# Kernel optimization log

Hardware: AMD Instinct MI355X
Metric: run time of the kernel (lower is better)

Reference implementation:

```python
import math
import jax, jax.numpy as jnp
from jax import lax
import numpy as np

D_MODEL = 1024
BATCH = 2
SEQ = 16384
DEPTH = 4

N_MEM = 256
EPS = 1e-5
N_EVEN = (DEPTH + 1) // 2
N_ODD = DEPTH // 2

SSD_HEADS = 16
SSD_HEAD_DIM = 64
SSD_INNER = SSD_HEADS * SSD_HEAD_DIM
SSD_GROUPS = 2
SSD_STATE = 64
SSD_CONV = 4
SSD_CHUNK = 128
SSD_XBC = SSD_INNER + 2 * SSD_GROUPS * SSD_STATE

GLA_HEADS = 4
GLA_KEY = D_MODEL // 2
GLA_VAL = D_MODEL
GLA_HK = GLA_KEY // GLA_HEADS
GLA_HV = GLA_VAL // GLA_HEADS
GLA_RANK = 16
GLA_TAU = 16.0
GLA_CHUNK = 64

IN_SPLITS = (SSD_INNER, SSD_XBC, SSD_HEADS, GLA_KEY, GLA_KEY, GLA_VAL, GLA_RANK, GLA_VAL)
IN_WIDTH = sum(IN_SPLITS)
MIX_WIDTH = SSD_INNER + GLA_VAL

DIFF_HEADS = 8
DIFF_HEAD_DIM = 64
DIFF_V_DIM = 2 * DIFF_HEAD_DIM
DIFF_QK = DIFF_HEADS * 2 * DIFF_HEAD_DIM
DIFF_QKV = 2 * DIFF_QK + DIFF_HEADS * DIFF_V_DIM
Q_BLOCK = 128

X_HEADS = 4
X_HEAD_DIM = D_MODEL // X_HEADS

D_FF = 4 * D_MODEL


def rmsnorm(x, w):
    xf = x.astype(jnp.float32)
    y = xf * lax.rsqrt(jnp.mean(xf * xf, axis=-1, keepdims=True) + EPS)
    return (y * w.astype(jnp.float32)).astype(x.dtype)


def causal_dwconv(x, w, b):
    k = w.shape[0]
    y = lax.conv_general_dilated(
        x, w[:, None, :].astype(x.dtype), window_strides=(1,), padding=[(k - 1, 0)],
        dimension_numbers=("NWC", "WIO", "NWC"), feature_group_count=x.shape[-1])
    return y + b.astype(x.dtype)


def to_chunks(t, size):
    b, l = t.shape[:2]
    return jnp.moveaxis(t.reshape(b, l // size, size, *t.shape[2:]), 1, 0)


def from_chunks(t):
    nc, b, q = t.shape[:3]
    return jnp.moveaxis(t, 0, 1).reshape(b, nc * q, *t.shape[3:])


def ssd_chunked(x, dt, a, bmat, cmat):
    f32 = jnp.float32
    b, l, h, p = x.shape
    g, n = bmat.shape[2:]
    e = h // g
    xdt = (x.astype(f32) * dt.astype(f32)[..., None]).reshape(b, l, g, e, p)
    loga = (dt.astype(f32) * a.astype(f32)).reshape(b, l, g, e)
    mask = jnp.tril(jnp.ones((SSD_CHUNK, SSD_CHUNK), dtype=bool))[None, :, :, None, None]

    def step(state, inp):
        xc, ac, bc, cc = inp
        cum = jnp.cumsum(ac, axis=1)
        seg = cum[:, :, None] - cum[:, None, :]
        decay = jnp.exp(jnp.where(mask, seg, -jnp.inf))
        scores = jnp.einsum("bqgn,bsgn->bqsg", cc, bc)
        y = jnp.einsum("bqsg,bqsge,bsgep->bqgep", scores, decay, xc)
        y = y + jnp.einsum("bqgn,bgepn->bqgep", cc, state) * jnp.exp(cum)[..., None]
        last = cum[:, -1]
        wts = jnp.exp(last[:, None] - cum)
        state = state * jnp.exp(last)[..., None, None] + jnp.einsum("bsge,bsgep,bsgn->bgepn", wts, xc, bc)
        return state, y

    state0 = jnp.zeros((b, g, e, p, n), f32)
    inputs = (to_chunks(xdt, SSD_CHUNK), to_chunks(loga, SSD_CHUNK),
              to_chunks(bmat.astype(f32), SSD_CHUNK), to_chunks(cmat.astype(f32), SSD_CHUNK))
    _, ys = lax.scan(step, state0, inputs)
    return from_chunks(ys).reshape(b, l, h, p).astype(x.dtype)


def gla_chunked(q, k, v, logg):
    f32 = jnp.float32
    b, l, h, dk = q.shape
    dv = v.shape[-1]
    mask = jnp.tril(jnp.ones((GLA_CHUNK, GLA_CHUNK), dtype=bool))[None, :, :, None, None]

    def step(s_state, inp):
        qc, kc, vc, gc = inp
        cum = jnp.cumsum(gc, axis=1)
        seg = cum[:, :, None] - cum[:, None, :]
        decay = jnp.exp(jnp.where(mask, seg, -jnp.inf))
        scores = jnp.einsum("bqhk,bshk,bqshk->bqsh", qc, kc, decay)
        o = jnp.einsum("bqsh,bshv->bqhv", scores, vc)
        o = o + jnp.einsum("bqhk,bhkv->bqhv", qc * jnp.exp(cum), s_state)
        last = cum[:, -1]
        s_state = s_state * jnp.exp(last)[..., None] + jnp.einsum(
            "bshk,bshv->bhkv", kc * jnp.exp(last[:, None] - cum), vc)
        return s_state, o

    s0 = jnp.zeros((b, h, dk, dv), f32)
    inputs = tuple(to_chunks(t.astype(f32), GLA_CHUNK) for t in (q, k, v, logg))
    _, os_ = lax.scan(step, s0, inputs)
    return from_chunks(os_).astype(v.dtype)


def ssd_gla_mixer(h, w_in, conv_w, conv_b, dt_bias, a_log, d_skip, ssd_norm, gla_w2, gla_b, gla_norm, w_out):
    b, l, _ = h.shape
    proj = h @ w_in
    z, xbc, dt, q, k, v, glr, r = jnp.split(proj, list(np.cumsum(IN_SPLITS)[:-1]), axis=-1)

    xbc = jax.nn.silu(causal_dwconv(xbc, conv_w, conv_b))
    xs, bm, cm = jnp.split(xbc, [SSD_INNER, SSD_INNER + SSD_GROUPS * SSD_STATE], axis=-1)
    xs = xs.reshape(b, l, SSD_HEADS, SSD_HEAD_DIM)
    bm = bm.reshape(b, l, SSD_GROUPS, SSD_STATE)
    cm = cm.reshape(b, l, SSD_GROUPS, SSD_STATE)
    dt = jax.nn.softplus((dt + dt_bias).astype(jnp.float32))
    a = -jnp.exp(a_log.astype(jnp.float32))
    y = ssd_chunked(xs, dt, a, bm, cm) + d_skip[:, None] * xs
    y = y.reshape(b, l, SSD_INNER) * jax.nn.silu(z)
    y = rmsnorm(y.reshape(b, l, SSD_GROUPS, SSD_INNER // SSD_GROUPS),
                ssd_norm.reshape(SSD_GROUPS, SSD_INNER // SSD_GROUPS)).reshape(b, l, SSD_INNER)

    q = q.reshape(b, l, GLA_HEADS, GLA_HK) * (GLA_HK ** -0.5)
    k = k.reshape(b, l, GLA_HEADS, GLA_HK)
    v = v.reshape(b, l, GLA_HEADS, GLA_HV)
    logg = jax.nn.log_sigmoid((glr @ gla_w2 + gla_b).astype(jnp.float32)) / GLA_TAU
    logg = logg.reshape(b, l, GLA_HEADS, GLA_HK)
    o = gla_chunked(q, k, v, logg)
    o = rmsnorm(o, gla_norm).reshape(b, l, GLA_VAL) * jax.nn.silu(r)

    return jnp.concatenate([y, o], axis=-1) @ w_out


def alibi_slopes(n):
    start = 2.0 ** (-8.0 / n)
    return np.array([start ** (i + 1) for i in range(n)], dtype=np.float32)


def diff_attention(h, w_qkv, lam_q1, lam_k1, lam_q2, lam_k2, subln, w_o, lambda_init):
    f32 = jnp.float32
    b, l, _ = h.shape
    qkv = h @ w_qkv
    q, k, v = jnp.split(qkv, [DIFF_QK, 2 * DIFF_QK], axis=-1)
    q = q.reshape(b, l, DIFF_HEADS, 2, DIFF_HEAD_DIM) * (DIFF_HEAD_DIM ** -0.5)
    k = k.reshape(b, l, DIFF_HEADS, 2, DIFF_HEAD_DIM)
    v = v.reshape(b, l, DIFF_HEADS, DIFF_V_DIM)
    lam = (jnp.exp(jnp.sum(lam_q1.astype(f32) * lam_k1.astype(f32)))
           - jnp.exp(jnp.sum(lam_q2.astype(f32) * lam_k2.astype(f32))) + lambda_init)
    slopes = jnp.asarray(alibi_slopes(DIFF_HEADS))[:, None, None]
    nb = l // Q_BLOCK
    qb = jnp.moveaxis(q.reshape(b, nb, Q_BLOCK, DIFF_HEADS, 2, DIFF_HEAD_DIM), 1, 0)
    kpos = jnp.arange(l)

    def block(args):
        qblk, i = args
        qpos = i * Q_BLOCK + jnp.arange(Q_BLOCK)
        dist = (qpos[:, None] - kpos[None, :]).astype(f32)
        bias = jnp.where(dist >= 0, -slopes * dist, -jnp.inf)
        s = jnp.einsum("bqhmd,bkhmd->bhmqk", qblk, k).astype(f32) + bias[None, :, None]
        p = jax.nn.softmax(s, axis=-1)
        attn = p[:, :, 0] - lam * p[:, :, 1]
        return jnp.einsum("bhqk,bkhv->bqhv", attn.astype(v.dtype), v)

    o = from_chunks(lax.map(block, (qb, jnp.arange(nb))))
    o = rmsnorm(o, subln) * (1.0 - lambda_init)
    return o.reshape(b, l, DIFF_HEADS * DIFF_V_DIM) @ w_o


def cross_attention(h, mem_n, wq, wkv, wo):
    b, l, _ = h.shape
    m = mem_n.shape[1]
    q = (h @ wq).reshape(b, l, X_HEADS, X_HEAD_DIM)
    k, v = jnp.split(mem_n @ wkv, 2, axis=-1)
    k = k.reshape(b, m, X_HEADS, X_HEAD_DIM)
    v = v.reshape(b, m, X_HEADS, X_HEAD_DIM)
    s = jnp.einsum("bqhd,bmhd->bhqm", q, k).astype(jnp.float32) * (X_HEAD_DIM ** -0.5)
    p = jax.nn.softmax(s, axis=-1)
    o = jnp.einsum("bhqm,bmhd->bqhd", p.astype(v.dtype), v)
    return o.reshape(b, l, D_MODEL) @ wo


def sq_relu_mlp(h, w1, w2):
    return jnp.square(jax.nn.relu(h @ w1)) @ w2


def setup_inputs(seed: int = 0) -> dict:
    key = jax.random.key(seed)
    ks = iter(jax.random.split(key, 40))

    def nrm(shape, scale):
        return jax.random.normal(next(ks), shape, jnp.float32) * scale

    def gain(shape):
        return 1.0 + nrm(shape, 0.02)

    x = nrm((BATCH, SEQ, D_MODEL), 1.0)
    mem = nrm((BATCH, N_MEM, D_MODEL), 1.0)
    ev_norm = gain((N_EVEN, D_MODEL))
    ev_w_in = nrm((N_EVEN, D_MODEL, IN_WIDTH), D_MODEL ** -0.5)
    ev_conv_w = nrm((N_EVEN, SSD_CONV, SSD_XBC), SSD_CONV ** -0.5)
    ev_conv_b = nrm((N_EVEN, SSD_XBC), 0.01)
    dt0 = jnp.exp(jax.random.uniform(next(ks), (N_EVEN, SSD_HEADS), jnp.float32,
                                     minval=math.log(1e-3), maxval=math.log(1e-1)))
    ev_dt_bias = dt0 + jnp.log(-jnp.expm1(-dt0))
    ev_a_log = jnp.log(jax.random.uniform(next(ks), (N_EVEN, SSD_HEADS), jnp.float32, minval=1.0, maxval=16.0))
    ev_d_skip = gain((N_EVEN, SSD_HEADS))
    ev_ssd_norm = gain((N_EVEN, SSD_INNER))
    ev_gla_w2 = nrm((N_EVEN, GLA_RANK, GLA_KEY), GLA_RANK ** -0.5)
    ev_gla_b = nrm((N_EVEN, GLA_KEY), 0.1)
    ev_gla_norm = gain((N_EVEN, GLA_HV))
    ev_w_out = nrm((N_EVEN, MIX_WIDTH, D_MODEL), MIX_WIDTH ** -0.5)
    od_norm = gain((N_ODD, D_MODEL))
    od_w_qkv = nrm((N_ODD, D_MODEL, DIFF_QKV), D_MODEL ** -0.5)
    od_lam_q1 = nrm((N_ODD, DIFF_HEAD_DIM), 0.1)
    od_lam_k1 = nrm((N_ODD, DIFF_HEAD_DIM), 0.1)
    od_lam_q2 = nrm((N_ODD, DIFF_HEAD_DIM), 0.1)
    od_lam_k2 = nrm((N_ODD, DIFF_HEAD_DIM), 0.1)
    od_subln = gain((N_ODD, DIFF_V_DIM))
    od_w_o = nrm((N_ODD, DIFF_HEADS * DIFF_V_DIM, D_MODEL), (DIFF_HEADS * DIFF_V_DIM) ** -0.5)
    xa_norm = gain((DEPTH, D_MODEL))
    xa_mem_norm = gain((DEPTH, D_MODEL))
    xa_wq = nrm((DEPTH, D_MODEL, D_MODEL), D_MODEL ** -0.5)
    xa_wkv = nrm((DEPTH, D_MODEL, 2 * D_MODEL), D_MODEL ** -0.5)
    xa_wo = nrm((DEPTH, D_MODEL, D_MODEL), D_MODEL ** -0.5)
    mlp_norm = gain((DEPTH, D_MODEL))
    mlp_w1 = nrm((DEPTH, D_MODEL, D_FF), D_MODEL ** -0.5)
# ... rest of the reference not shown
```

## Files before the change

### kernel.hip

```cpp
#include <hip/hip_runtime.h>
#include <hip/hip_cooperative_groups.h>
#include <cstdio>
#include <cstdint>
#include <cmath>
namespace cg = cooperative_groups;

namespace pg8 {
#define PG8_LAS __attribute__((address_space(3)))
typedef unsigned short bf16_t;
typedef short bf16x8 __attribute__((ext_vector_type(8)));
typedef float f32x4 __attribute__((ext_vector_type(4)));
typedef unsigned u32x4 __attribute__((ext_vector_type(4)));
constexpr int BM = 256, BK = 64, HALF = 128, HTB = HALF * BK * 2, STAGE_BYTES = 8 * HTB, NXCD = 8, WGM = 8;

__host__ __device__ __forceinline__ int lds_byte(int r, int c) { const int st = (r >> 4) * 2 + (c >> 5), rr = r & 15, cc = c & 31, ob = rr * 64 + cc * 2; return st * 1024 + (ob ^ (((ob >> 9) & 1) << 5)); }
__host__ __device__ __forceinline__ void stage_rc(int b, int& R, int& C) { const int st = b / 1024, sb = b % 1024, swz = sb ^ (((sb >> 9) & 1) << 5); R = (st >> 1) * 16 + swz / 64; C = (st & 1) * 32 + (swz % 64) / 2; }
__host__ __device__ __forceinline__ int perm32(int rho) { const int n = rho >> 4, i = rho & 15; return 8 * (i >> 2) + 4 * n + (i & 3); }

struct Unit { int pm, pn; };
struct Gemm { const bf16_t* A; const bf16_t* Bt; int M, N, K, lda, ldb; long a_pn, b_pn, b_b; int pm_per_b; };

struct StaticOrder {
    int nM, nN, nwg, G, c;
    __host__ __device__ void init(int M, int N, int G_, int c_) { nM = M / BM; nN = N / BM; nwg = nM * nN; G = G_; c = c_; }
// ... 1 lines not shown
        const long L = (long)i * G + c; if (L >= nwg) return false;
        int wgid = (int)L; { const int q = nwg / NXCD, r = nwg % NXCD, xcd = wgid % NXCD, off = wgid / NXCD; wgid = (xcd < r ? xcd * (q + 1) : r * (q + 1) + (xcd - r) * q) + off; }
        const int nig = WGM * nN, gid = wgid / nig, fm = gid * WGM, gsz = (nM - fm) < WGM ? (nM - fm) : WGM;
        u.pm = fm + ((wgid % nig) % gsz); u.pn = (wgid % nig) / gsz; return true;
    }
    __device__ __forceinline__ void ptrs(const Unit& u, const Gemm& g, const char*& a, const char*& b) const {
        a = (const char*)(g.A + (size_t)u.pm * BM * g.lda + (size_t)u.pn * g.a_pn);
        b = (const char*)(g.Bt + (size_t)u.pn * g.b_pn + (size_t)(u.pm / g.pm_per_b) * g.b_b);
    }
    __device__ __forceinline__ void a_ready(const Unit&) const {}
    __device__ __forceinline__ void done(const Unit&) const {}
};

__device__ __forceinline__ unsigned cvt_pk_bf16(float lo, float hi) { unsigned r; asm volatile("v_cvt_pk_bf16_f32 %0, %1, %2" : "=v"(r) : "v"(lo), "v"(hi)); return r; }

struct EpiU {
    static constexpr bool PERM = true, AFTER_DRAIN = false;
    int mode;
    bf16_t* O; int ldc; int act; int scale_cols; float scale;
    float* small_out; int small_pn;
    const float* base; const bf16_t* baseb; bf16_t* outb;
    __device__ __forceinline__ void operator()(const f32x4 (&acc)[2][2][4][2], const Unit& u, int wr, int wc, int fr, int fq) const {
        const int row0 = u.pm * BM + wr * 64 + fr; const int col0 = u.pn * BM + wc * 32 + 8 * fq;
        if (mode == 0) {
            if (small_out && u.pn == small_pn) {
                if (wc == 0) {
#pragma unroll
                    for (int ai = 0; ai < 2; ++ai)
#pragma unroll
                        for (int m = 0; m < 4; ++m) { float* p = small_out + (size_t)(row0 + ai * HALF + m * 16) * 32 + 8 * fq; *(f32x4*)p = acc[ai][0][m][0]; *(f32x4*)(p + 4) = acc[ai][0][m][1]; }
                }
                return;
            }
#pragma unroll
            for (int ai = 0; ai < 2; ++ai)
#pragma unroll
                for (int m = 0; m < 4; ++m) { bf16_t* rowp = O + (size_t)(row0 + ai * HALF + m * 16) * ldc + col0;
#pragma unroll
                    for (int bj = 0; bj < 2; ++bj) { f32x4 v0 = acc[ai][bj][m][0], v1 = acc[ai][bj][m][1];
                        if (act == 1) {
#pragma unroll
                            for (int e = 0; e < 4; ++e) { float t0 = fmaxf(v0[e], 0.f), t1 = fmaxf(v1[e], 0.f); v0[e] = t0 * t0; v1[e] = t1 * t1; } }
                        const float sc = (col0 + bj * HALF < scale_cols) ? scale : 1.f;
                        v0 = v0 * sc; v1 = v1 * sc; u32x4 w; w.x = cvt_pk_bf16(v0[0], v0[1]); w.y = cvt_pk_bf16(v0[2], v0[3]); w.z = cvt_pk_bf16(v1[0], v1[1]); w.w = cvt_pk_bf16(v1[2], v1[3]);
                        *(u32x4*)(rowp + bj * HALF) = w; } }
        } else {
#pragma unroll
            for (int ai = 0; ai < 2; ++ai)
#pragma unroll
                for (int m = 0; m < 4; ++m) { const size_t off = (size_t)(row0 + ai * HALF + m * 16) * ldc + col0;
#pragma unroll
                    for (int bj = 0; bj < 2; ++bj) { f32x4 b0, b1;
                        if (baseb) { const u32x4 wv = *(const u32x4*)(baseb + off + bj * HALF);
                            b0 = (f32x4){__builtin_bit_cast(float, wv.x << 16), __builtin_bit_cast(float, wv.x & 0xffff0000u), __builtin_bit_cast(float, wv.y << 16), __builtin_bit_cast(float, wv.y & 0xffff0000u)};
                            b1 = (f32x4){__builtin_bit_cast(float, wv.z << 16), __builtin_bit_cast(float, wv.z & 0xffff0000u), __builtin_bit_cast(float, wv.w << 16), __builtin_bit_cast(float, wv.w & 0xffff0000u)}; }
                        else { const float* bp = base + off + bj * HALF; b0 = *(const f32x4*)bp; b1 = *(const f32x4*)(bp + 4); }
                        const f32x4 x0 = b0 + acc[ai][bj][m][0], x1 = b1 + acc[ai][bj][m][1];
                        u32x4 w; w.x = cvt_pk_bf16(x0[0], x0[1]); w.y = cvt_pk_bf16(x0[2], x0[3]); w.z = cvt_pk_bf16(x1[0], x1[1]); w.w = cvt_pk_bf16(x1[2], x1[3]);
                        *(u32x4*)(outb + off + bj * HALF) = w; } }
        }
    }
};

template <class Epi, class Sched, bool ALIGN_EPI = false, bool SP2 = false>
__device__ __forceinline__ void gemm_phase(PG8_LAS unsigned char* lds, const Gemm g, const Sched& S, const Epi& E, const int tid) {
    const int wid = __builtin_amdgcn_readfirstlane(tid >> 6), lane = tid & 63, wr = wid >> 2, wc = wid & 3, fr = lane & 15, fq = lane >> 4;
    const int K = g.K, nt = K / BK;
    unsigned voffA[2], voffB[2];
#pragma unroll
    for (int i = 0; i < 2; ++i) { int R, C; stage_rc(tid * 16 + i * 8192, R, C); const int Rb = Epi::PERM ? ((R & ~31) + perm32(R & 31)) : R;
        voffA[i] = (unsigned)(R * g.lda + C) * 2u; voffB[i] = (unsigned)(Rb * g.ldb + C) * 2u; }
    const size_t kstep = (size_t)(BK * 2);
    const size_t hstepA = (size_t)HALF * g.lda * 2, hstepB = (size_t)HALF * g.ldb * 2;
    const unsigned ldsw = (unsigned)wid * 1024u;
// ... 134 lines not shown
DI unsigned pk2(float lo, float hi) { f32x2_t v = {lo, hi}; bf16x2_t b = __builtin_convertvector(v, bf16x2_t); return __builtin_bit_cast(unsigned, b); }
DI float bf2f(unsigned h) { return __builtin_bit_cast(float, h << 16); }
DI float bflo(unsigned w) { return __builtin_bit_cast(float, w << 16); }
DI float bfhi(unsigned w) { return __builtin_bit_cast(float, w & 0xffff0000u); }
DI float wave_sum(float v) {
#pragma unroll
    for (int o = 1; o < 64; o <<= 1) v += __shfl_xor(v, o);
    return v;
}
DI float wave_max(float v) {
#pragma unroll
    for (int o = 1; o < 64; o <<= 1) v = fmaxf(v, __shfl_xor(v, o));
    return v;
}
DI float siluf(float x) { return x * __builtin_amdgcn_rcpf(1.f + __builtin_amdgcn_exp2f(-1.4426950408889634f * x)); }
DI float softplusf(float x) { return x > 20.f ? x : log1pf(__expf(x)); }
DI bf16x8 lds16(ldsp p, int off) { return *(LAS bf16x8*)(p + off); }
DI s16x4 lds8(ldsp p, int off) { return *(LAS s16x4*)(p + off); }
DI bf16x8 cat8(s16x4 a, s16x4 b) { return __builtin_shufflevector(a, b, 0, 1, 2, 3, 4, 5, 6, 7); }
DI f32x4 mfma16(bf16x8 a, bf16x8 b, f32x4 c) { return __builtin_amdgcn_mfma_f32_16x16x32_bf16(a, b, c, 0, 0, 0); }
DI f32x16 mfma32(bf16x8 a, bf16x8 b, f32x16 c) { return __builtin_amdgcn_mfma_f32_32x32x16_bf16(a, b, c, 0, 0, 0); }
DI int crow(int r, int hi) { return (r & 3) + 8 * (r >> 2) + 4 * hi; }
DI float max3f(float a, float b, float c) { float r; asm("v_max3_f32 %0, %1, %2, %3" : "=v"(r) : "v"(a), "v"(b), "v"(c)); return r; }
#define LDS_FENCE() asm volatile("s_waitcnt lgkmcnt(0)" ::: "memory")

DI void rms_rows_bf16(const float* x, const float* w, bf16* out, int nrows, int gw, int NGW, int lane) {
    for (int m = 2 * gw; m < nrows; m += 2 * NGW) {
        const f32x4* xr0 = (const f32x4*)(x + (size_t)m * D_) + lane; const f32x4* xr1 = xr0 + D_ / 4;
        f32x4 v0[4], v1[4]; float s0 = 0.f, s1 = 0.f;
#pragma unroll
        for (int j = 0; j < 4; ++j) { v0[j] = xr0[64 * j]; v1[j] = xr1[64 * j]; }
// ... 25 lines not shown
            v[8] = bflo(rb[u].x); v[9] = bfhi(rb[u].x); v[10] = bflo(rb[u].y); v[11] = bfhi(rb[u].y); v[12] = bflo(rb[u].z); v[13] = bfhi(rb[u].z); v[14] = bflo(rb[u].w); v[15] = bfhi(rb[u].w);
            float s = 0.f;
#pragma unroll
            for (int i = 0; i < 16; ++i) s += v[i] * v[i];
            const float r = rsqrtf(wave_sum(s) * (1.f / D_) + EPS_);
#pragma unroll
            for (int i = 0; i < 16; ++i) v[i] = v[i] * r * wv[i >> 2][i & 3];
            if (TO_F32) { f32x4* o = (f32x4*)(outf + (size_t)(m + u) * D_ + lane * 16);
#pragma unroll
                for (int j = 0; j < 4; ++j) o[j] = (f32x4){v[4 * j], v[4 * j + 1], v[4 * j + 2], v[4 * j + 3]}; }
            else { u32x4 a, b; a.x = pk2(v[0], v[1]); a.y = pk2(v[2], v[3]); a.z = pk2(v[4], v[5]); a.w = pk2(v[6], v[7]); b.x = pk2(v[8], v[9]); b.y = pk2(v[10], v[11]); b.z = pk2(v[12], v[13]); b.w = pk2(v[14], v[15]);
                u32x4* o = (u32x4*)(outb + (size_t)(m + u) * D_ + lane * 16); o[0] = a; o[1] = b; }
        }
    }
}
DI void rms_rows_f32_inplace(float* x, const float* w, int nrows, int gw, int NGW, int lane) {
    for (int m = gw; m < nrows; m += NGW) {
        f32x4* xr = (f32x4*)(x + (size_t)m * D_) + lane;
        f32x4 v[4]; float s = 0.f;
#pragma unroll
        for (int j = 0; j < 4; ++j) { v[j] = xr[64 * j]; s += (v[j].x * v[j].x + v[j].y * v[j].y) + (v[j].z * v[j].z + v[j].w * v[j].w); }
        const float rstd = rsqrtf(wave_sum(s) * (1.f / D_) + EPS_);
#pragma unroll
        for (int j = 0; j < 4; ++j) { const f32x4 wv = ((const f32x4*)w)[lane + 64 * j]; xr[64 * j] = v[j] * rstd * wv; }
    }
}

DI int map_plain(int d, int off) { return d + off; }
DI int map_win(int d) { if (d < 2304) return d; if (d < 3328) return d + 16; if (d < 4352) return d + 1056; if (d < 4368) return d - 4352 + 2304; if (d < 4384) return d; return -1; }
DI void conv_item(const float* W, int ldn, int K, bf16* WT, int nrows, int mode, int off, LAS float* scr, int item, int lane) {
    const int nblk = nrows / 32, kb = item / nblk, nb = item % nblk, k0 = 64 * kb, n0 = 32 * nb;
    const int d = n0 + (lane & 31); const int sc = mode ? map_win(d) : map_plain(d, off);
#pragma unroll 8
    for (int i = 0; i < 32; ++i) { const int kk = 2 * i + (lane >> 5); scr[kk * 33 + (lane & 31)] = sc >= 0 ? W[(size_t)(k0 + kk) * ldn + sc] : 0.f; }
    LDS_FENCE();
    const int c = lane & 7;
#pragma unroll
    for (int j = 0; j < 4; ++j) { const int n = (lane >> 3) + 8 * j; const LAS float* s = scr + (8 * c) * 33 + n;
        u32x4 o; o.x = pk2(s[0 * 33], s[1 * 33]); o.y = pk2(s[2 * 33], s[3 * 33]); o.z = pk2(s[4 * 33], s[5 * 33]); o.w = pk2(s[6 * 33], s[7 * 33]);
        *(u32x4*)(WT + (size_t)(n0 + n) * K + k0 + 8 * c) = o; }
    LDS_FENCE();
}

DI void prep_unit(int unit, bf16* PROJ, float* SMALL, bf16* KT, float* DG, bf16* TAIL, const float* gla_w2, const float* gla_b, const float* dt_bias, const float* a_log,
                  const float* conv_w, const float* conv_b, ldsp lds, int tid) {
    asm volatile("" : "+v"(tid));
    const int rowbase = unit * 128;
    LAS float* sm = (LAS float*)lds; LAS float* dtL = (LAS float*)(lds + 16384);
    for (int i = tid; i < 128 * 32 / 4; i += 512) ((LAS f32x4*)sm)[i] = ((const f32x4*)(SMALL + (size_t)rowbase * 32))[i];
    __syncthreads();
    if (tid < 16) {
        const int h = tid; const float a = -__expf(a_log[h]), bias = dt_bias[h]; float cum = 0.f;
        for (int tt = 0; tt < 128; ++tt) { const float dtv = softplusf(sm[tt * 32 + h] + bias); cum += dtv * a; dtL[tt * 16 + h] = dtv;
            SMALL[((size_t)rowbase + tt) * 32 + h] = dtv; SMALL[((size_t)rowbase + tt) * 32 + 16 + h] = cum; }
// ... 601 lines not shown
            XB_SPIN(xb_ld(&bar[XB_XGEN(b.x)]) == gen, bar);
            __builtin_amdgcn_fence(__ATOMIC_ACQUIRE, "agent");
            asm volatile("s_waitcnt vmcnt(0)" ::: "memory");
        }
    }
    __syncthreads();
}

struct Args { const float* in[31]; float* out; unsigned char* ws; float lam_init[2]; int ph_lo, ph_hi; };
constexpr int NPL = 15, NPH = 4 * NPL + 1;

DI pg8::Gemm mk_gemm(const bf16* A, const bf16* Bt, int M, int N, int K, int lda, int ldb) {
    pg8::Gemm g; g.A = A; g.Bt = Bt; g.M = M; g.N = N; g.K = K; g.lda = lda; g.ldb = ldb; g.a_pn = 0; g.b_pn = (long)256 * ldb; g.b_b = 0; g.pm_per_b = 1 << 30; return g;
}
DI pg8::EpiU mk_store(bf16* O, int ldc, int act, int scale_cols, float scale) {
    pg8::EpiU e; e.mode = 0; e.O = O; e.ldc = ldc; e.act = act; e.scale_cols = scale_cols; e.scale = scale; e.small_out = nullptr; e.small_pn = -1; e.base = nullptr; e.baseb = nullptr; e.outb = nullptr; return e;
}
DI pg8::EpiU mk_res(const float* base, const bf16* baseb, bf16* outb) {
    pg8::EpiU e; e.mode = 1; e.O = nullptr; e.ldc = D_; e.act = 0; e.scale_cols = 0; e.scale = 1.f; e.small_out = nullptr; e.small_pn = -1; e.base = base; e.baseb = baseb; e.outb = outb; return e;
}

__global__ void __launch_bounds__(512, 2) mega_fwd(Args a) {
    extern __shared__ __attribute__((aligned(16))) unsigned char lds_raw[];
    ldsp lds = (ldsp)lds_raw;
    cg::grid_group grid = cg::this_grid();
    volatile LAS unsigned* bst = (volatile LAS unsigned*)(lds + LDS_BYTES - 16);
    if (threadIdx.x < 4) bst[threadIdx.x] = 0u;
    __syncthreads();
    const XcdBarrier xbar = xcd_barrier_post((unsigned*)(a.ws + 4096), bst);
    const int G = gridDim.x, blk = blockIdx.x, NGW = G * 8;
    for (int ph = a.ph_lo; ph < a.ph_hi; ++ph) {
        int tid = threadIdx.x; asm volatile("" : "+v"(tid));
        const int lane = tid & 63, wave = __builtin_amdgcn_readfirstlane(tid >> 6), gw = blk * 8 + wave;
        unsigned char* ws = a.ws;
        bf16* XN = (bf16*)(ws + WS_XN); bf16* BIG = (bf16*)(ws + WS_BIG); bf16* VT = (bf16*)(ws + WS_VT); bf16* ORAW = (bf16*)a.out;   bf16* XR = (bf16*)(ws + WS_ORAW);
        float* SMALL = (float*)(ws + WS_SMALL); bf16* MEMN = (bf16*)(ws + WS_MEMN); bf16* KX = (bf16*)(ws + WS_KX); bf16* VXT = (bf16*)(ws + WS_VXT);
        bf16* KT = (bf16*)(ws + WS_KT); float* DG = (float*)(ws + WS_DG); bf16* TAIL = (bf16*)(ws + WS_DG + 1 * MiB);
        bf16* WA = (bf16*)(ws + WS_WA); bf16* WV = (bf16*)(ws + WS_WV); bf16* WOUT = (bf16*)(ws + WS_WOUT); bf16* WQ = (bf16*)(ws + WS_WQ); bf16* WKV = (bf16*)(ws + WS_WKV);
        bf16* WXO = (bf16*)(ws + WS_WXO); bf16* W1 = (bf16*)(ws + WS_W1); bf16* W2 = (bf16*)(ws + WS_W2);
        bf16* QX = BIG; bf16* SP = BIG + (size_t)T_ * 1024; bf16* OX = BIG + (size_t)2 * T_ * 1024;
        bf16* OATT = (bf16*)(ws + WS_BIG + 132 * MiB);

        const int layer = ph / NPL, k = ph % NPL;
        const bool even = !(layer & 1); const int li = layer >> 1;
        bool did = true; int nj = 0;
        const bool x_in = (layer == 0 && k <= 5);
        if (ph == NPH - 1) {
            rms_rows_from_bf16<true>(XR, a.in[30], nullptr, a.out, T_, gw, NGW, lane);
        } else if (k == 0) {
            LAS float* scr = (LAS float*)(lds + wave * 16384);
            const float* wq = a.in[24] + (size_t)layer * 1024 * 1024; const float* wkv = a.in[25] + (size_t)layer * 1024 * 2048; const float* wxo = a.in[26] + (size_t)layer * 1024 * 1024;
            const float* w1 = a.in[28] + (size_t)layer * 1024 * 4096; const float* w2 = a.in[29] + (size_t)layer * 4096 * 1024;
            const int I_Q = 16 * 32, I_KV = 16 * 64, I_XO = 16 * 32, I_1 = 16 * 128, I_2 = 64 * 32;
            const int I_A = even ? 16 * 144 : 16 * 64, I_V = 16 * 32, I_O = even ? 32 * 32 : 16 * 32;
            const int NIT = I_Q + I_KV + I_XO + I_1 + I_2 + I_A + I_V + I_O;
            for (int it = gw; it < NIT; it += NGW) {
                int r = it;
                if (r < I_Q) { conv_item(wq, 1024, 1024, WQ, 1024, 0, 0, scr, r, lane); continue; } r -= I_Q;
                if (r < I_KV) { conv_item(wkv, 2048, 1024, WKV, 2048, 0, 0, scr, r, lane); continue; } r -= I_KV;
                if (r < I_XO) { conv_item(wxo, 1024, 1024, WXO, 1024, 0, 0, scr, r, lane); continue; } r -= I_XO;
                if (r < I_1) { conv_item(w1, 4096, 1024, W1, 4096, 0, 0, scr, r, lane); continue; } r -= I_1;
                if (r < I_2) { conv_item(w2, 1024, 4096, W2, 1024, 0, 0, scr, r, lane); continue; } r -= I_2;
                if (even) {
                    const float* win = a.in[3] + (size_t)li * 1024 * 5408; const float* wout = a.in[13] + (size_t)li * 2048 * 1024;
                    if (r < I_A) { conv_item(win, 5408, 1024, WA, 4608, 1, 0, scr, r, lane); continue; } r -= I_A;
                    if (r < I_V) { conv_item(win, 5408, 1024, WV, 1024, 0, 3344, scr, r, lane); continue; } r -= I_V;
                    conv_item(wout, 1024, 2048, WOUT, 1024, 0, 0, scr, r, lane);
                } else {
                    const float* wqkv = a.in[15] + (size_t)li * 1024 * 3072; const float* wo = a.in[21] + (size_t)li * 1024 * 1024;
                    if (r < I_A) { conv_item(wqkv, 3072, 1024, WA, 2048, 0, 0, scr, r, lane); continue; } r -= I_A;
                    if (r < I_V) { conv_item(wqkv, 3072, 1024, WV, 1024, 0, 2048, scr, r, lane); continue; } r -= I_V;
                    conv_item(wo, 1024, 1024, WOUT, 1024, 0, 0, scr, r, lane);
                }
            }
            if (x_in) rms_rows_bf16(a.in[0], a.in[2], XN, T_, gw, NGW, lane);
            else rms_rows_from_bf16<false>(XR, (even ? a.in[2] : a.in[14]) + (size_t)li * 1024, XN, nullptr, T_, gw, NGW, lane);
            rms_rows_bf16(a.in[1], a.in[23] + (size_t)layer * 1024, MEMN, 512, gw, NGW, lane);
            if (blk == 0 && tid < 64) ((float*)ws)[tid] = 0.f;
        } else if (k == 1) { nj = 4;
        } else if (k == 2) {
            if (even) { for (int u = blk; u < T_ / 128; u += G) prep_unit(u, BIG, SMALL, KT, DG, TAIL, a.in[10] + (size_t)li * 16 * 512, a.in[11] + (size_t)li * 512, a.in[6] + li * 16, a.in[7] + li * 16, a.in[4] + (size_t)li * 4 * 1280, a.in[5] + (size_t)li * 1280, lds, tid); }
            else {
                qk_norms(BIG, (float*)ws, gw, NGW, lane);
                xcd_barrier(xbar);
                {
                    const int x = blk & 7, j = blk >> 3, bb = (x >> 1) & 1, br = x & 1, grp = x >> 2;
#pragma unroll 1
                    for (int u = 0; u < 8; ++u) { const int s = u >> 1; const int head = grp ? (s == 0 ? 6 : s == 1 ? 4 : s == 2 ? 3 : 2) : (s == 0 ? 7 : s == 1 ? 5 : s == 2 ? 1 : 0);
                        attn_unit(bb, 2 * head + br, (u & 1) ? j : 63 - j, BIG, VT, OATT, (const float*)ws, lds, tid); }
                }
            }
        } else if (k == 3) {
            if (even) {
                for (int j = blk; j < 64; j += G) {
                    if (j < 32) ssd_chain(j >> 4, j & 15, BIG, SMALL, TAIL, a.in[8] + li * 16, lds, tid);
                    else { const int i2 = j - 32; gla_chain(i2 >> 4, (i2 >> 2) & 3, i2 & 3, BIG, KT, VT, DG, ORAW, lds, tid); }
                }
            } else combine_rows(OATT, XN, a.in[16] + li * 64, a.in[17] + li * 64, a.in[18] + li * 64, a.in[19] + li * 64, a.in[20] + li * 128, a.lam_init[li], gw, NGW, lane);
        } else if (k == 4) {
            if (even) gate_rows(BIG, ORAW, a.in[9] + (size_t)li * 1024, a.in[12] + (size_t)li * 256, gw, NGW, lane);
            else nj = 1;
        } else if (k == 5) { if (even) nj = 1; else did = false;
        } else if (k == 6) { rms_rows_from_bf16<false>(XR, a.in[22] + (size_t)layer * 1024, XN, nullptr, T_, gw, NGW, lane);
        } else if (k == 9) { softmax_rows256(SP, T_ * 4, gw, NGW, lane);
        } else if (k == 12) { rms_rows_from_bf16<false>(XR, a.in[27] + (size_t)layer * 1024, XN, nullptr, T_, gw, NGW, lane);
        } else nj = 1;
        for (int j = 0; j < nj; ++j) {
            pg8::Gemm g = mk_gemm(XN, WA, T_, 1024, 1024, 1024, 1024); pg8::EpiU e = mk_store(BIG, 1024, 0, 0, 1.f);
            if (k == 1) {
                if (j == 0) { if (even) { g = mk_gemm(XN, WA, T_, 4608, 1024, 1024, 1024); e = mk_store(BIG, PROJ_LD, 0, 0, 1.f); e.small_out = SMALL; e.small_pn = 17; }
                              else { g = mk_gemm(XN, WA, T_, 2048, 1024, 1024, 1024); e = mk_store(BIG, QK_LD, 0, 1024, 0.125f * 1.4426950408889634f); } }
                else if (j == 1) { g = mk_gemm(WV, XN, 1024, T_, 1024, 1024, 1024); e = mk_store(VT, VT_LD, 0, 0, 1.f); }
                else if (j == 2) { g = mk_gemm(MEMN, WKV, 512, 1024, 1024, 1024, 1024); e = mk_store(KX, 1024, 0, 0, 1.f); }
                else { g = mk_gemm(WKV + (size_t)1024 * 1024, MEMN, 1024, 512, 1024, 1024, 1024); e = mk_store(VXT, 512, 0, 0, 1.f); }
            } else if (k == 4) { g = mk_gemm(XN, WOUT, T_, 1024, 1024, 1024, 1024); e = mk_res(nullptr, XR, XR);
            } else if (k == 5) {
                g = mk_gemm(ORAW, WOUT, T_, 1024, 2048, 2048, 2048); e = x_in ? mk_res(a.in[0], nullptr, XR) : mk_res(nullptr, XR, XR);
            } else if (k == 7) { g = mk_gemm(XN, WQ, T_, 1024, 1024, 1024, 1024); e = mk_store(QX, 1024, 0, 1024, 0.0625f);
            } else if (k == 8) { g = mk_gemm(QX, KX, T_, 1024, 256, 1024, 1024); g.a_pn = 256; g.b_pn = 256; g.b_b = (long)256 * 1024; g.pm_per_b = 64; e = mk_store(SP, 1024, 0, 0, 1.f);
            } else if (k == 10) { g = mk_gemm(SP, VXT, T_, 1024, 256, 1024, 512); g.a_pn = 256; g.b_pn = (long)256 * 512; g.b_b = 256; g.pm_per_b = 64; e = mk_store(OX, 1024, 0, 0, 1.f);
            } else if (k == 11) { g = mk_gemm(OX, WXO, T_, 1024, 1024, 1024, 1024); e = mk_res(nullptr, XR, XR);
            } else if (k == 13) { g = mk_gemm(XN, W1, T_, 4096, 1024, 1024, 1024); e = mk_store(BIG, 4096, 1, 0, 1.f);
            } else if (k == 14) { g = mk_gemm(BIG, W2, T_, 1024, 4096, 4096, 4096); e = mk_res(nullptr, XR, XR); }
            pg8::StaticOrder S; S.init(g.M, g.N, G, (blk + 64 * j * (j >= 2)) % G);
            pg8::gemm_phase<pg8::EpiU, pg8::StaticOrder, true, true>(lds, g, S, e, tid);
        }
        if (did && ph + 1 < a.ph_hi) { if (ph == 0) grid.sync(); else xcd_barrier(xbar); }
    }
}

extern "C" void kernel_launch(void* const* d_in, const int* in_sizes, int n_in, void* d_out, int out_size, void* d_ws, size_t ws_size, hipStream_t stream) {
    static int grid = 0;
    if (grid == 0) {
        if (n_in != 31 || out_size != T_ * D_ || ws_size < WS_END) { fprintf(stderr, "kernel_launch: unexpected problem (n_in %d out %d ws %zu)\n", n_in, out_size, ws_size); grid = -1; return; }
        int dev = 0, cus = 0, per_cu = 0;
        hipGetDevice(&dev); hipDeviceGetAttribute(&cus, hipDeviceAttributeMultiprocessorCount, dev);
        if (hipFuncSetAttribute((const void*)mega_fwd, hipFuncAttributeMaxDynamicSharedMemorySize, LDS_BYTES) != hipSuccess) { fprintf(stderr, "kernel_launch: hipFuncSetAttribute failed\n"); grid = -1; return; }
        if (hipOccupancyMaxActiveBlocksPerMultiprocessor(&per_cu, (const void*)mega_fwd, 512, LDS_BYTES) != hipSuccess || per_cu < 1) { fprintf(stderr, "kernel_launch: occupancy query says %d\n", per_cu); per_cu = 1; }
// ... 23 lines not shown
```

Measured before the change: 9.445 ms.

## Fold RMSNorm into GEMMs via per-row sum-of-squares from residual epilogues

Residual-add GEMM epilogues now also write partial per-row sums of squares, and the RMSNorm weights are folded into the bf16 weight conversion. Downstream GEMMs then read the raw residual XR and apply the per-row (or per-column, for transposed V) rsqrt scale in their epilogue, so the standalone RMSNorm passes (phases 6 and 12 and the per-layer input norm) are dropped. This removes full passes over the T×1024 activation, at the cost of extra epilogue work and normalising after a bf16 rounding of the un-normalised input, which changes numerics. Softplus is also rewritten in a more stable form.

```diff
diff --git a/kernel.hip b/kernel.hip
--- a/kernel.hip
+++ b/kernel.hip
@@ -39,11 +39,17 @@
 
 __device__ __forceinline__ unsigned cvt_pk_bf16(float lo, float hi) { unsigned r; asm volatile("v_cvt_pk_bf16_f32 %0, %1, %2" : "=v"(r) : "v"(lo), "v"(hi)); return r; }
 
+__device__ __forceinline__ float rstd16(const float* p) {
+    const f32x4 a = *(const f32x4*)p, b = *(const f32x4*)(p + 4), c = *(const f32x4*)(p + 8), d = *(const f32x4*)(p + 12);
+    const float s = (((a[0] + a[1]) + (a[2] + a[3])) + ((b[0] + b[1]) + (b[2] + b[3]))) + (((c[0] + c[1]) + (c[2] + c[3])) + ((d[0] + d[1]) + (d[2] + d[3])));
+    return rsqrtf(s * (1.f / 1024.f) + 1e-5f);
+}
 struct EpiU {
     static constexpr bool PERM = true, AFTER_DRAIN = false;
     int mode;
     bf16_t* O; int ldc; int act; int scale_cols; float scale;
     float* small_out; int small_pn;
+    float* ssq; const float* nssq; int nmode;
     const float* base; const bf16_t* baseb; bf16_t* outb;
     __device__ __forceinline__ void operator()(const f32x4 (&acc)[2][2][4][2], const Unit& u, int wr, int wc, int fr, int fq) const {
         const int row0 = u.pm * BM + wr * 64 + fr; const int col0 = u.pn * BM + wc * 32 + 8 * fq;
@@ -53,16 +59,23 @@
 #pragma unroll
                     for (int ai = 0; ai < 2; ++ai)
 #pragma unroll
-                        for (int m = 0; m < 4; ++m) { float* p = small_out + (size_t)(row0 + ai * HALF + m * 16) * 32 + 8 * fq; *(f32x4*)p = acc[ai][0][m][0]; *(f32x4*)(p + 4) = acc[ai][0][m][1]; }
+                        for (int m = 0; m < 4; ++m) { const int rr = row0 + ai * HALF + m * 16; const float rsc = (nmode == 1) ? rstd16(nssq + (size_t)rr * 16) : 1.f;
+                            float* p = small_out + (size_t)rr * 32 + 8 * fq; *(f32x4*)p = acc[ai][0][m][0] * rsc; *(f32x4*)(p + 4) = acc[ai][0][m][1] * rsc; }
                 }
                 return;
             }
+            f32x4 csc[2][2];
+#pragma unroll
+            for (int bj = 0; bj < 2; ++bj)
+#pragma unroll
+                for (int e = 0; e < 4; ++e) { csc[bj][0][e] = (nmode == 2) ? rstd16(nssq + (size_t)(col0 + bj * HALF + e) * 16) : 1.f; csc[bj][1][e] = (nmode == 2) ? rstd16(nssq + (size_t)(col0 + bj * HALF + 4 + e) * 16) : 1.f; }
 #pragma unroll
             for (int ai = 0; ai < 2; ++ai)
 #pragma unroll
                 for (int m = 0; m < 4; ++m) { bf16_t* rowp = O + (size_t)(row0 + ai * HALF + m * 16) * ldc + col0;
-#pragma unroll
-                    for (int bj = 0; bj < 2; ++bj) { f32x4 v0 = acc[ai][bj][m][0], v1 = acc[ai][bj][m][1];
+                    const float rsc = (nmode == 1) ? rstd16(nssq + (size_t)(row0 + ai * HALF + m * 16) * 16) : 1.f;
+#pragma unroll
+                    for (int bj = 0; bj < 2; ++bj) { f32x4 v0 = acc[ai][bj][m][0] * rsc * csc[bj][0], v1 = acc[ai][bj][m][1] * rsc * csc[bj][1];
                         if (act == 1) {
 #pragma unroll
                             for (int e = 0; e < 4; ++e) { float t0 = fmaxf(v0[e], 0.f), t1 = fmaxf(v1[e], 0.f); v0[e] = t0 * t0; v1[e] = t1 * t1; } }
@@ -73,7 +86,7 @@
 #pragma unroll
             for (int ai = 0; ai < 2; ++ai)
 #pragma unroll
-                for (int m = 0; m < 4; ++m) { const size_t off = (size_t)(row0 + ai * HALF + m * 16) * ldc + col0;
+                for (int m = 0; m < 4; ++m) { const size_t off = (size_t)(row0 + ai * HALF + m * 16) * ldc + col0; float ss = 0.f;
 #pragma unroll
                     for (int bj = 0; bj < 2; ++bj) { f32x4 b0, b1;
                         if (baseb) { const u32x4 wv = *(const u32x4*)(baseb + off + bj * HALF);
@@ -82,7 +95,11 @@
                         else { const float* bp = base + off + bj * HALF; b0 = *(const f32x4*)bp; b1 = *(const f32x4*)(bp + 4); }
                         const f32x4 x0 = b0 + acc[ai][bj][m][0], x1 = b1 + acc[ai][bj][m][1];
                         u32x4 w; w.x = cvt_pk_bf16(x0[0], x0[1]); w.y = cvt_pk_bf16(x0[2], x0[3]); w.z = cvt_pk_bf16(x1[0], x1[1]); w.w = cvt_pk_bf16(x1[2], x1[3]);
-                        *(u32x4*)(outb + off + bj * HALF) = w; } }
+                        *(u32x4*)(outb + off + bj * HALF) = w;
+                        ss += (x0[0] * x0[0] + x0[1] * x0[1]) + (x0[2] * x0[2] + x0[3] * x0[3]) + (x1[0] * x1[0] + x1[1] * x1[1]) + (x1[2] * x1[2] + x1[3] * x1[3]); }
+                    ss += __shfl_xor(ss, 16); ss += __shfl_xor(ss, 32);
+                    if (fq == 0) ssq[(size_t)(row0 + ai * HALF + m * 16) * 16 + u.pn * 4 + wc] = ss;
+                }
         }
     }
 };
@@ -247,7 +264,11 @@
     return v;
 }
 DI float siluf(float x) { return x * __builtin_amdgcn_rcpf(1.f + __builtin_amdgcn_exp2f(-1.4426950408889634f * x)); }
-DI float softplusf(float x) { return x > 20.f ? x : log1pf(__expf(x)); }
+DI float softplusf(float x) {
+    const float e = __expf(-fabsf(x));
+    const float l = (e < 0.01f) ? e * (1.f - e * (0.5f - e * (1.f / 3.f))) : __logf(1.f + e);
+    return fmaxf(x, 0.f) + l;
+}
 DI bf16x8 lds16(ldsp p, int off) { return *(LAS bf16x8*)(p + off); }
 DI s16x4 lds8(ldsp p, int off) { return *(LAS s16x4*)(p + off); }
 DI bf16x8 cat8(s16x4 a, s16x4 b) { return __builtin_shufflevector(a, b, 0, 1, 2, 3, 4, 5, 6, 7); }
@@ -303,6 +324,19 @@
         }
     }
 }
+DI void xb_rows(const float* x, bf16* out, float* ssq, int nrows, int gw, int NGW, int lane) {
+    for (int m = gw; m < nrows; m += NGW) {
+        const f32x4* xr = (const f32x4*)(x + (size_t)m * D_) + lane;
+        f32x4 v[4]; float s = 0.f;
+#pragma unroll
+        for (int j = 0; j < 4; ++j) { v[j] = xr[64 * j]; s += (v[j].x * v[j].x + v[j].y * v[j].y) + (v[j].z * v[j].z + v[j].w * v[j].w); }
+        s = wave_sum(s);
+        u32x2* o8 = (u32x2*)(out + (size_t)m * D_) + lane;
+#pragma unroll
+        for (int j = 0; j < 4; ++j) { u32x2 o; o.x = pk2(v[j].x, v[j].y); o.y = pk2(v[j].z, v[j].w); o8[64 * j] = o; }
+        if (lane < 16) ssq[(size_t)m * 16 + lane] = (lane == 0) ? s : 0.f;
+    }
+}
 DI void rms_rows_f32_inplace(float* x, const float* w, int nrows, int gw, int NGW, int lane) {
     for (int m = gw; m < nrows; m += NGW) {
         f32x4* xr = (f32x4*)(x + (size_t)m * D_) + lane;
@@ -317,16 +351,18 @@
 
 DI int map_plain(int d, int off) { return d + off; }
 DI int map_win(int d) { if (d < 2304) return d; if (d < 3328) return d + 16; if (d < 4352) return d + 1056; if (d < 4368) return d - 4352 + 2304; if (d < 4384) return d; return -1; }
-DI void conv_item(const float* W, int ldn, int K, bf16* WT, int nrows, int mode, int off, LAS float* scr, int item, int lane) {
+DI void conv_item(const float* W, int ldn, int K, bf16* WT, int nrows, int mode, int off, LAS float* scr, int item, int lane, const float* kscale = nullptr) {
     const int nblk = nrows / 32, kb = item / nblk, nb = item % nblk, k0 = 64 * kb, n0 = 32 * nb;
     const int d = n0 + (lane & 31); const int sc = mode ? map_win(d) : map_plain(d, off);
 #pragma unroll 8
     for (int i = 0; i < 32; ++i) { const int kk = 2 * i + (lane >> 5); scr[kk * 33 + (lane & 31)] = sc >= 0 ? W[(size_t)(k0 + kk) * ldn + sc] : 0.f; }
     LDS_FENCE();
     const int c = lane & 7;
+    f32x4 ka = (f32x4){1.f, 1.f, 1.f, 1.f}, kb2 = ka;
+    if (kscale) { ka = *(const f32x4*)(kscale + k0 + 8 * c); kb2 = *(const f32x4*)(kscale + k0 + 8 * c + 4); }
 #pragma unroll
     for (int j = 0; j < 4; ++j) { const int n = (lane >> 3) + 8 * j; const LAS float* s = scr + (8 * c) * 33 + n;
-        u32x4 o; o.x = pk2(s[0 * 33], s[1 * 33]); o.y = pk2(s[2 * 33], s[3 * 33]); o.z = pk2(s[4 * 33], s[5 * 33]); o.w = pk2(s[6 * 33], s[7 * 33]);
+        u32x4 o; o.x = pk2(s[0 * 33] * ka[0], s[1 * 33] * ka[1]); o.y = pk2(s[2 * 33] * ka[2], s[3 * 33] * ka[3]); o.z = pk2(s[4 * 33] * kb2[0], s[5 * 33] * kb2[1]); o.w = pk2(s[6 * 33] * kb2[2], s[7 * 33] * kb2[3]);
         *(u32x4*)(WT + (size_t)(n0 + n) * K + k0 + 8 * c) = o; }
     LDS_FENCE();
 }
@@ -958,10 +994,10 @@
     pg8::Gemm g; g.A = A; g.Bt = Bt; g.M = M; g.N = N; g.K = K; g.lda = lda; g.ldb = ldb; g.a_pn = 0; g.b_pn = (long)256 * ldb; g.b_b = 0; g.pm_per_b = 1 << 30; return g;
 }
 DI pg8::EpiU mk_store(bf16* O, int ldc, int act, int scale_cols, float scale) {
-    pg8::EpiU e; e.mode = 0; e.O = O; e.ldc = ldc; e.act = act; e.scale_cols = scale_cols; e.scale = scale; e.small_out = nullptr; e.small_pn = -1; e.base = nullptr; e.baseb = nullptr; e.outb = nullptr; return e;
-}
-DI pg8::EpiU mk_res(const float* base, const bf16* baseb, bf16* outb) {
-    pg8::EpiU e; e.mode = 1; e.O = nullptr; e.ldc = D_; e.act = 0; e.scale_cols = 0; e.scale = 1.f; e.small_out = nullptr; e.small_pn = -1; e.base = base; e.baseb = baseb; e.outb = outb; return e;
+    pg8::EpiU e; e.mode = 0; e.O = O; e.ldc = ldc; e.act = act; e.scale_cols = scale_cols; e.scale = scale; e.small_out = nullptr; e.small_pn = -1; e.base = nullptr; e.baseb = nullptr; e.outb = nullptr; e.ssq = nullptr; e.nssq = nullptr; e.nmode = 0; return e;
+}
+DI pg8::EpiU mk_res(const float* base, const bf16* baseb, bf16* outb, float* ssq) {
+    pg8::EpiU e; e.mode = 1; e.ssq = ssq; e.nssq = nullptr; e.nmode = 0; e.O = nullptr; e.ldc = D_; e.act = 0; e.scale_cols = 0; e.scale = 1.f; e.small_out = nullptr; e.small_pn = -1; e.base = base; e.baseb = baseb; e.outb = outb; return e;
 }
 
 __global__ void __launch_bounds__(512, 2) mega_fwd(Args a) {
@@ -974,10 +1010,10 @@
     const XcdBarrier xbar = xcd_barrier_post((unsigned*)(a.ws + 4096), bst);
     const int G = gridDim.x, blk = blockIdx.x, NGW = G * 8;
     for (int ph = a.ph_lo; ph < a.ph_hi; ++ph) {
-        int tid = threadIdx.x; asm volatile("" : "+v"(tid));
-        const int lane = tid & 63, wave = __builtin_amdgcn_readfirstlane(tid >> 6), gw = blk * 8 + wave;
+#define PHASE_IDS int tid = threadIdx.x; asm volatile("" : "+v"(tid)); const int lane = tid & 63, wave = __builtin_amdgcn_readfirstlane(tid >> 6), gw = blk * 8 + wave; (void)lane; (void)gw; (void)wave;
         unsigned char* ws = a.ws;
         bf16* XN = (bf16*)(ws + WS_XN); bf16* BIG = (bf16*)(ws + WS_BIG); bf16* VT = (bf16*)(ws + WS_VT); bf16* ORAW = (bf16*)a.out;   bf16* XR = (bf16*)(ws + WS_ORAW);
+        float* SSQ_M = (float*)a.out; float* SSQ_X = (float*)(ws + WS_SMALL); float* SSQ_F = (float*)(ws + WS_SMALL + 2 * MiB);
         float* SMALL = (float*)(ws + WS_SMALL); bf16* MEMN = (bf16*)(ws + WS_MEMN); bf16* KX = (bf16*)(ws + WS_KX); bf16* VXT = (bf16*)(ws + WS_VXT);
         bf16* KT = (bf16*)(ws + WS_KT); float* DG = (float*)(ws + WS_DG); bf16* TAIL = (bf16*)(ws + WS_DG + 1 * MiB);
         bf16* WA = (bf16*)(ws + WS_WA); bf16* WV = (bf16*)(ws + WS_WV); bf16* WOUT = (bf16*)(ws + WS_WOUT); bf16* WQ = (bf16*)(ws + WS_WQ); bf16* WKV = (bf16*)(ws + WS_WKV);
@@ -989,9 +1025,9 @@
         const bool even = !(layer & 1); const int li = layer >> 1;
         bool did = true; int nj = 0;
         const bool x_in = (layer == 0 && k <= 5);
-        if (ph == NPH - 1) {
+        if (ph == NPH - 1) { PHASE_IDS
             rms_rows_from_bf16<true>(XR, a.in[30], nullptr, a.out, T_, gw, NGW, lane);
-        } else if (k == 0) {
+        } else if (k == 0) { PHASE_IDS
             LAS float* scr = (LAS float*)(lds + wave * 16384);
             const float* wq = a.in[24] + (size_t)layer * 1024 * 1024; const float* wkv = a.in[25] + (size_t)layer * 1024 * 2048; const float* wxo = a.in[26] + (size_t)layer * 1024 * 1024;
             const float* w1 = a.in[28] + (size_t)layer * 1024 * 4096; const float* w2 = a.in[29] + (size_t)layer * 4096 * 1024;
@@ -1000,29 +1036,28 @@
             const int NIT = I_Q + I_KV + I_XO + I_1 + I_2 + I_A + I_V + I_O;
             for (int it = gw; it < NIT; it += NGW) {
                 int r = it;
-                if (r < I_Q) { conv_item(wq, 1024, 1024, WQ, 1024, 0, 0, scr, r, lane); continue; } r -= I_Q;
+                if (r < I_Q) { conv_item(wq, 1024, 1024, WQ, 1024, 0, 0, scr, r, lane, a.in[22] + (size_t)layer * 1024); continue; } r -= I_Q;
                 if (r < I_KV) { conv_item(wkv, 2048, 1024, WKV, 2048, 0, 0, scr, r, lane); continue; } r -= I_KV;
                 if (r < I_XO) { conv_item(wxo, 1024, 1024, WXO, 1024, 0, 0, scr, r, lane); continue; } r -= I_XO;
-                if (r < I_1) { conv_item(w1, 4096, 1024, W1, 4096, 0, 0, scr, r, lane); continue; } r -= I_1;
+                if (r < I_1) { conv_item(w1, 4096, 1024, W1, 4096, 0, 0, scr, r, lane, a.in[27] + (size_t)layer * 1024); continue; } r -= I_1;
                 if (r < I_2) { conv_item(w2, 1024, 4096, W2, 1024, 0, 0, scr, r, lane); continue; } r -= I_2;
                 if (even) {
                     const float* win = a.in[3] + (size_t)li * 1024 * 5408; const float* wout = a.in[13] + (size_t)li * 2048 * 1024;
-                    if (r < I_A) { conv_item(win, 5408, 1024, WA, 4608, 1, 0, scr, r, lane); continue; } r -= I_A;
-                    if (r < I_V) { conv_item(win, 5408, 1024, WV, 1024, 0, 3344, scr, r, lane); continue; } r -= I_V;
+                    if (r < I_A) { conv_item(win, 5408, 1024, WA, 4608, 1, 0, scr, r, lane, a.in[2] + (size_t)li * 1024); continue; } r -= I_A;
+                    if (r < I_V) { conv_item(win, 5408, 1024, WV, 1024, 0, 3344, scr, r, lane, a.in[2] + (size_t)li * 1024); continue; } r -= I_V;
                     conv_item(wout, 1024, 2048, WOUT, 1024, 0, 0, scr, r, lane);
                 } else {
                     const float* wqkv = a.in[15] + (size_t)li * 1024 * 3072; const float* wo = a.in[21] + (size_t)li * 1024 * 1024;
-                    if (r < I_A) { conv_item(wqkv, 3072, 1024, WA, 2048, 0, 0, scr, r, lane); continue; } r -= I_A;
-                    if (r < I_V) { conv_item(wqkv, 3072, 1024, WV, 1024, 0, 2048, scr, r, lane); continue; } r -= I_V;
+                    if (r < I_A) { conv_item(wqkv, 3072, 1024, WA, 2048, 0, 0, scr, r, lane, a.in[14] + (size_t)li * 1024); continue; } r -= I_A;
+                    if (r < I_V) { conv_item(wqkv, 3072, 1024, WV, 1024, 0, 2048, scr, r, lane, a.in[14] + (size_t)li * 1024); continue; } r -= I_V;
                     conv_item(wo, 1024, 1024, WOUT, 1024, 0, 0, scr, r, lane);
                 }
             }
-            if (x_in) rms_rows_bf16(a.in[0], a.in[2], XN, T_, gw, NGW, lane);
-            else rms_rows_from_bf16<false>(XR, (even ? a.in[2] : a.in[14]) + (size_t)li * 1024, XN, nullptr, T_, gw, NGW, lane);
+            if (layer == 0) xb_rows(a.in[0], XR, SSQ_M, T_, gw, NGW, lane);
             rms_rows_bf16(a.in[1], a.in[23] + (size_t)layer * 1024, MEMN, 512, gw, NGW, lane);
             if (blk == 0 && tid < 64) ((float*)ws)[tid] = 0.f;
         } else if (k == 1) { nj = 4;
-        } else if (k == 2) {
+        } else if (k == 2) { PHASE_IDS
             if (even) { for (int u = blk; u < T_ / 128; u += G) prep_unit(u, BIG, SMALL, KT, DG, TAIL, a.in[10] + (size_t)li * 16 * 512, a.in[11] + (size_t)li * 512, a.in[6] + li * 16, a.in[7] + li * 16, a.in[4] + (size_t)li * 4 * 1280, a.in[5] + (size_t)li * 1280, lds, tid); }
             else {
                 qk_norms(BIG, (float*)ws, gw, NGW, lane);
@@ -1034,38 +1069,39 @@
                         attn_unit(bb, 2 * head + br, (u & 1) ? j : 63 - j, BIG, VT, OATT, (const float*)ws, lds, tid); }
                 }
             }
-        } else if (k == 3) {
+        } else if (k == 3) { PHASE_IDS
             if (even) {
                 for (int j = blk; j < 64; j += G) {
                     if (j < 32) ssd_chain(j >> 4, j & 15, BIG, SMALL, TAIL, a.in[8] + li * 16, lds, tid);
                     else { const int i2 = j - 32; gla_chain(i2 >> 4, (i2 >> 2) & 3, i2 & 3, BIG, KT, VT, DG, ORAW, lds, tid); }
                 }
             } else combine_rows(OATT, XN, a.in[16] + li * 64, a.in[17] + li * 64, a.in[18] + li * 64, a.in[19] + li * 64, a.in[20] + li * 128, a.lam_init[li], gw, NGW, lane);
-        } else if (k == 4) {
+        } else if (k == 4) { PHASE_IDS
             if (even) gate_rows(BIG, ORAW, a.in[9] + (size_t)li * 1024, a.in[12] + (size_t)li * 256, gw, NGW, lane);
             else nj = 1;
         } else if (k == 5) { if (even) nj = 1; else did = false;
-        } else if (k == 6) { rms_rows_from_bf16<false>(XR, a.in[22] + (size_t)layer * 1024, XN, nullptr, T_, gw, NGW, lane);
-        } else if (k == 9) { softmax_rows256(SP, T_ * 4, gw, NGW, lane);
-        } else if (k == 12) { rms_rows_from_bf16<false>(XR, a.in[27] + (size_t)layer * 1024, XN, nullptr, T_, gw, NGW, lane);
+        } else if (k == 6) { did = false;
+        } else if (k == 9) { PHASE_IDS softmax_rows256(SP, T_ * 4, gw, NGW, lane);
+        } else if (k == 12) { did = false;
         } else nj = 1;
-        for (int j = 0; j < nj; ++j) {
+        for (int j = 0; j < nj; ++j) { PHASE_IDS
             pg8::Gemm g = mk_gemm(XN, WA, T_, 1024, 1024, 1024, 1024); pg8::EpiU e = mk_store(BIG, 1024, 0, 0, 1.f);
             if (k == 1) {
-                if (j == 0) { if (even) { g = mk_gemm(XN, WA, T_, 4608, 1024, 1024, 1024); e = mk_store(BIG, PROJ_LD, 0, 0, 1.f); e.small_out = SMALL; e.small_pn = 17; }
-                              else { g = mk_gemm(XN, WA, T_, 2048, 1024, 1024, 1024); e = mk_store(BIG, QK_LD, 0, 1024, 0.125f * 1.4426950408889634f); } }
-                else if (j == 1) { g = mk_gemm(WV, XN, 1024, T_, 1024, 1024, 1024); e = mk_store(VT, VT_LD, 0, 0, 1.f); }
+                if (j == 0) { if (even) { g = mk_gemm(XR, WA, T_, 4608, 1024, 1024, 1024); e = mk_store(BIG, PROJ_LD, 0, 0, 1.f); e.small_out = SMALL; e.small_pn = 17; }
+                              else { g = mk_gemm(XR, WA, T_, 2048, 1024, 1024, 1024); e = mk_store(BIG, QK_LD, 0, 1024, 0.125f * 1.4426950408889634f); }
+                              e.nssq = SSQ_M; e.nmode = 1; }
+                else if (j == 1) { g = mk_gemm(WV, XR, 1024, T_, 1024, 1024, 1024); e = mk_store(VT, VT_LD, 0, 0, 1.f); e.nssq = SSQ_M; e.nmode = 2; }
                 else if (j == 2) { g = mk_gemm(MEMN, WKV, 512, 1024, 1024, 1024, 1024); e = mk_store(KX, 1024, 0, 0, 1.f); }
                 else { g = mk_gemm(WKV + (size_t)1024 * 1024, MEMN, 1024, 512, 1024, 1024, 1024); e = mk_store(VXT, 512, 0, 0, 1.f); }
-            } else if (k == 4) { g = mk_gemm(XN, WOUT, T_, 1024, 1024, 1024, 1024); e = mk_res(nullptr, XR, XR);
+            } else if (k == 4) { g = mk_gemm(XN, WOUT, T_, 1024, 1024, 1024, 1024); e = mk_res(nullptr, XR, XR, SSQ_X);
             } else if (k == 5) {
-                g = mk_gemm(ORAW, WOUT, T_, 1024, 2048, 2048, 2048); e = x_in ? mk_res(a.in[0], nullptr, XR) : mk_res(nullptr, XR, XR);
-            } else if (k == 7) { g = mk_gemm(XN, WQ, T_, 1024, 1024, 1024, 1024); e = mk_store(QX, 1024, 0, 1024, 0.0625f);
+                g = mk_gemm(ORAW, WOUT, T_, 1024, 2048, 2048, 2048); e = mk_res(nullptr, XR, XR, SSQ_X);
+            } else if (k == 7) { g = mk_gemm(XR, WQ, T_, 1024, 1024, 1024, 1024); e = mk_store(QX, 1024, 0, 1024, 0.0625f); e.nssq = SSQ_X; e.nmode = 1;
             } else if (k == 8) { g = mk_gemm(QX, KX, T_, 1024, 256, 1024, 1024); g.a_pn = 256; g.b_pn = 256; g.b_b = (long)256 * 1024; g.pm_per_b = 64; e = mk_store(SP, 1024, 0, 0, 1.f);
             } else if (k == 10) { g = mk_gemm(SP, VXT, T_, 1024, 256, 1024, 512); g.a_pn = 256; g.b_pn = (long)256 * 512; g.b_b = 256; g.pm_per_b = 64; e = mk_store(OX, 1024, 0, 0, 1.f);
-            } else if (k == 11) { g = mk_gemm(OX, WXO, T_, 1024, 1024, 1024, 1024); e = mk_res(nullptr, XR, XR);
-            } else if (k == 13) { g = mk_gemm(XN, W1, T_, 4096, 1024, 1024, 1024); e = mk_store(BIG, 4096, 1, 0, 1.f);
-            } else if (k == 14) { g = mk_gemm(BIG, W2, T_, 1024, 4096, 4096, 4096); e = mk_res(nullptr, XR, XR); }
+            } else if (k == 11) { g = mk_gemm(OX, WXO, T_, 1024, 1024, 1024, 1024); e = mk_res(nullptr, XR, XR, SSQ_F);
+            } else if (k == 13) { g = mk_gemm(XR, W1, T_, 4096, 1024, 1024, 1024); e = mk_store(BIG, 4096, 1, 0, 1.f); e.nssq = SSQ_F; e.nmode = 1;
+            } else if (k == 14) { g = mk_gemm(BIG, W2, T_, 1024, 4096, 4096, 4096); e = mk_res(nullptr, XR, XR, SSQ_M); }
             pg8::StaticOrder S; S.init(g.M, g.N, G, (blk + 64 * j * (j >= 2)) % G);
             pg8::gemm_phase<pg8::EpiU, pg8::StaticOrder, true, true>(lds, g, S, e, tid);
         }
```

New measurement: 9.345 ms. No clear change (-1.1%).
